# Optimization experiments

Measured on AMD Instinct MI355X. Metric: run time of the kernel, lower is better.

Reference implementation:

```python
"""Two post-norm (DeepNorm) hybrid layers of a flow-matching backbone over latent tokens.

Inputs:
  x      (BATCH, SEQ, D_MODEL)      noisy latent tokens, flattened grid t -> (t // GRID_W, t % GRID_W)
  c      (BATCH, D_MODEL)           per-sample conditioning vector (timestep + pooled condition)
  ctx    (BATCH, CTX_LEN, D_MODEL)  context tokens, an un-noised prefix passing through the same layers
  c_ctx  (D_MODEL,)                 learned constant conditioning vector used for the context tokens
  per-layer parameters stacked on a leading DEPTH axis.
Output:
  (BATCH, SEQ, D_MODEL) latent stream after DEPTH layers.

Each layer: adaLN modulation -> one combined input projection whose columns are split among three
parallel head groups (multi-head latent attention, differential attention, chunked spatial-gating MLP)
-> concatenation -> one output projection -> gated DeepNorm post-LayerNorm residual -> gated MLP with a
centred depthwise convolution -> gated DeepNorm post-LayerNorm residual.
Latent queries attend in one softmax over all context keys plus all latent keys; context queries attend to
context keys only. Context tokens carry no position; latent tokens use 2-D axial rotary positions.
"""
import math
import jax
import jax.numpy as jnp
from jax import lax

D_MODEL = 1024
BATCH = 2
SEQ = 8192
DEPTH = 2

CTX_LEN = 256
GRID_W = 64
D_MIX = D_MODEL
MLA_HEADS = 4
MLA_W = D_MIX // 2
MLA_DV = MLA_W // MLA_HEADS
MLA_NOPE = 128
MLA_ROPE = 64
Q_LORA = 384
KV_LORA = 256
DIFF_HEADS = 4
DIFF_W = D_MIX // 4
DIFF_DV = DIFF_W // DIFF_HEADS
DIFF_DQK = DIFF_DV // 2
CHUNK_W = D_MIX - MLA_W - DIFF_W
CHUNK_GROUPS = 4
CHUNK_GW = CHUNK_W // CHUNK_GROUPS
CHUNK = 128
D_FF = 2816
CONV_W = 3
Q_BLOCK = 128
ROPE_BASE = 10000.0
EPS = 1e-6
DN_ALPHA = (2 * DEPTH) ** 0.25
DN_BETA = (8 * DEPTH) ** -0.25
MLA_SCALE = (MLA_NOPE + MLA_ROPE) ** -0.5
DIFF_SCALE = DIFF_DQK ** -0.5
IN_SPLITS = [Q_LORA,
             Q_LORA + KV_LORA,
             Q_LORA + KV_LORA + MLA_ROPE,
             Q_LORA + KV_LORA + MLA_ROPE + DIFF_W,
             Q_LORA + KV_LORA + MLA_ROPE + 2 * DIFF_W,
             Q_LORA + KV_LORA + MLA_ROPE + 3 * DIFF_W]
IN_W = Q_LORA + KV_LORA + MLA_ROPE + 3 * DIFF_W + 2 * CHUNK_W


PARAM_NAMES = ["ada_w", "ada_b", "w_in", "mla_gq", "mla_wuq", "mla_gkv", "mla_wukv",
               "diff_lq1", "diff_lk1", "diff_lq2", "diff_lk2", "diff_subln_g",
               "sgu_ln_g", "sgu_ln_b", "sgu_ws", "sgu_bs", "w_o", "ln1_g", "ln1_b",
               "ffn_wup", "ffn_convw", "ffn_convb", "ffn_wdown", "ln2_g", "ln2_b"]


def layer_norm(x, g, b):
    xf = x.astype(jnp.float32)
    mu = jnp.mean(xf, -1, keepdims=True)
    var = jnp.mean(jnp.square(xf - mu), -1, keepdims=True)
    return ((xf - mu) * lax.rsqrt(var + EPS)).astype(x.dtype) * g + b


def rms_norm(x, g):
    xf = x.astype(jnp.float32)
    return (xf * lax.rsqrt(jnp.mean(xf * xf, -1, keepdims=True) + EPS)).astype(x.dtype) * g


def rope_1d(x, pos):
    n = x.shape[-1] // 2
    inv = ROPE_BASE ** (-jnp.arange(n, dtype=jnp.float32) / n)
    ang = pos.astype(jnp.float32)[:, None] * inv[None, :]
    cos = jnp.cos(ang)[None, :, None, :].astype(x.dtype)
    sin = jnp.sin(ang)[None, :, None, :].astype(x.dtype)
    x1, x2 = x[..., :n], x[..., n:]
    return jnp.concatenate([x1 * cos - x2 * sin, x2 * cos + x1 * sin], -1)


def axial_rope(x, rows, cols):
    half = x.shape[-1] // 2
    return jnp.concatenate([rope_1d(x[..., :half], rows), rope_1d(x[..., half:], cols)], -1)


def attention(q, k, v, scale):
    B, Sq, H, Dk = q.shape
    Dv = v.shape[-1]
    nblk = Sq // Q_BLOCK
    qb = jnp.moveaxis(q.reshape(B, nblk, Q_BLOCK, H, Dk), 1, 0)

    def one_block(qblk):
        s = jnp.einsum('bqhd,bkhd->bhqk', qblk, k).astype(jnp.float32) * scale
        p = jax.nn.softmax(s, axis=-1).astype(v.dtype)
        return jnp.einsum('bhqk,bkhd->bqhd', p, v)

    o = lax.map(one_block, qb)
    return jnp.moveaxis(o, 0, 1).reshape(B, Sq, H, Dv)


def project_stream(z, p, rows, cols):
    B, S, _ = z.shape
    if rows is None:
        rot = lambda t: t
    else:
        rot = lambda t: axial_rope(t, rows, cols)
    q_lat, kv_lat, k_r, dq, dk, dv, zch = jnp.split(z, IN_SPLITS, axis=-1)
    qm = (rms_norm(q_lat, p["mla_gq"]) @ p["mla_wuq"]).reshape(B, S, MLA_HEADS, MLA_NOPE + MLA_ROPE)
    qm = jnp.concatenate([qm[..., :MLA_NOPE], rot(qm[..., MLA_NOPE:])], -1)
    kvm = (rms_norm(kv_lat, p["mla_gkv"]) @ p["mla_wukv"]).reshape(B, S, MLA_HEADS, MLA_NOPE + MLA_DV)
    kr = rot(k_r[:, :, None, :])
    km = jnp.concatenate([kvm[..., :MLA_NOPE], jnp.broadcast_to(kr, (B, S, MLA_HEADS, MLA_ROPE))], -1)
    vm = kvm[..., MLA_NOPE:]

    def two_maps(t):
        t = t.reshape(B, S, DIFF_HEADS, 2, DIFF_DQK)
        return rot(jnp.swapaxes(t, 2, 3).reshape(B, S, 2 * DIFF_HEADS, DIFF_DQK))

    qd = two_maps(dq)
    kd = two_maps(dk)
    vd = jnp.tile(dv.reshape(B, S, DIFF_HEADS, DIFF_DV), (1, 1, 2, 1))
    return qm, km, vm, qd, kd, vd, zch


def chunk_mix(z, p):
    z = jax.nn.gelu(z)
    u, v = jnp.split(z, 2, axis=-1)
    v = layer_norm(v, p["sgu_ln_g"], p["sgu_ln_b"])
    B, S, _ = v.shape
    vg = v.reshape(B, S // CHUNK, CHUNK, CHUNK_GROUPS, CHUNK_GW)
    mixed = jnp.einsum('gpq,bnqgc->bnpgc', p["sgu_ws"], vg) + p["sgu_bs"].T[None, None, :, :, None]
    return u * mixed.reshape(B, S, CHUNK_W)


def mixer(h, hc, rows, cols, p, layer_idx, need_ctx):
    qm, km, vm, qd, kd, vd, zch = project_stream(h @ p["w_in"], p, rows, cols)
    qmc, kmc, vmc, qdc, kdc, vdc, zchc = project_stream(hc @ p["w_in"], p, None, None)
    lam_init = 0.8 - 0.6 * math.exp(-0.3 * layer_idx)
    lam = (jnp.exp(jnp.sum(p["diff_lq1"] * p["diff_lk1"]))
           - jnp.exp(jnp.sum(p["diff_lq2"] * p["diff_lk2"])) + lam_init)

    def merge(o_m, o_d, z_c):
        Bn, Sn = o_m.shape[:2]
        d = o_d[:, :, :DIFF_HEADS] - lam * o_d[:, :, DIFF_HEADS:]
        d = rms_norm(d, p["diff_subln_g"]) * (1.0 - lam_init)
        y = jnp.concatenate([o_m.reshape(Bn, Sn, MLA_W), d.reshape(Bn, Sn, DIFF_W), chunk_mix(z_c, p)], -1)
        return y @ p["w_o"]

    o_m = attention(qm, jnp.concatenate([kmc, km], 1), jnp.concatenate([vmc, vm], 1), MLA_SCALE)
    o_d = attention(qd, jnp.concatenate([kdc, kd], 1), jnp.concatenate([vdc, vd], 1), DIFF_SCALE)
    y = merge(o_m, o_d, zch)
    yc = None
    if need_ctx:
        yc = merge(attention(qmc, kmc, vmc, MLA_SCALE), attention(qdc, kdc, vdc, DIFF_SCALE), zchc)
    return y, yc


def dwconv3(h, w, b):
    hp = jnp.pad(h, ((0, 0), (1, 1), (0, 0)))
    return hp[:, :-2] * w[0] + hp[:, 1:-1] * w[1] + hp[:, 2:] * w[2] + b


def conv_ffn(h, p):
    u = dwconv3(h @ p["ffn_wup"], p["ffn_convw"], p["ffn_convb"])
    gate, val = jnp.split(u, 2, axis=-1)
    return (jax.nn.silu(gate) * val) @ p["ffn_wdown"]


def layer(x, xc, mod, modc, rows, cols, p, layer_idx, need_ctx):
    sh1, sc1, g1, sh2, sc2, g2 = jnp.split(mod, 6, axis=-1)
    csh1, csc1, cg1, csh2, csc2, cg2 = jnp.split(modc, 6, axis=-1)
    y, yc = mixer(x * (1.0 + sc1) + sh1, xc * (1.0 + csc1) + csh1, rows, cols, p, layer_idx, need_ctx)
    x = layer_norm(DN_ALPHA * x + g1 * y, p["ln1_g"], p["ln1_b"])
    x = layer_norm(DN_ALPHA * x + g2 * conv_ffn(x * (1.0 + sc2) + sh2, p), p["ln2_g"], p["ln2_b"])
    if need_ctx:
        xc = layer_norm(DN_ALPHA * xc + cg1 * yc, p["ln1_g"], p["ln1_b"])
        xc = layer_norm(DN_ALPHA * xc + cg2 * conv_ffn(xc * (1.0 + csc2) + csh2, p), p["ln2_g"], p["ln2_b"])
    return x, xc


def setup_inputs(seed: int = 0) -> dict:
    key = jax.random.key(seed)
    ks = iter(jax.random.split(key, 40))
    f32 = jnp.float32
    nrm = lambda shape, s: jax.random.normal(next(ks), shape, f32) * s
    gain = lambda shape: 1.0 + nrm(shape, 0.02)
    L = DEPTH
    return {
        "x": nrm((BATCH, SEQ, D_MODEL), 1.0),
        "c": nrm((BATCH, D_MODEL), 1.0),
        "ctx": nrm((BATCH, CTX_LEN, D_MODEL), 1.0),
        "c_ctx": nrm((D_MODEL,), 1.0),
        "ada_w": nrm((L, D_MODEL, 6 * D_MODEL), 0.5 * D_MODEL ** -0.5),
        "ada_b": nrm((L, 6 * D_MODEL), 0.02),
        "w_in": nrm((L, D_MODEL, IN_W), D_MODEL ** -0.5),
        "mla_gq": gain((L, Q_LORA)),
        "mla_wuq": nrm((L, Q_LORA, MLA_HEADS * (MLA_NOPE + MLA_ROPE)), Q_LORA ** -0.5),
        "mla_gkv": gain((L, KV_LORA)),
        "mla_wukv": nrm((L, KV_LORA, MLA_HEADS * (MLA_NOPE + MLA_DV)), KV_LORA ** -0.5),
        "diff_lq1": nrm((L, DIFF_DQK), 0.1),
        "diff_lk1": nrm((L, DIFF_DQK), 0.1),
        "diff_lq2": nrm((L, DIFF_DQK), 0.1),
        "diff_lk2": nrm((L, DIFF_DQK), 0.1),
        "diff_subln_g": gain((L, DIFF_DV)),
        "sgu_ln_g": gain((L, CHUNK_W)),
        "sgu_ln_b": nrm((L, CHUNK_W), 0.02),
        "sgu_ws": nrm((L, CHUNK_GROUPS, CHUNK, CHUNK), CHUNK ** -0.5),
        "sgu_bs": gain((L, CHUNK_GROUPS, CHUNK)),
        "w_o": nrm((L, D_MIX, D_MODEL), DN_BETA * D_MIX ** -0.5),
        "ln1_g": gain((L, D_MODEL)),
        "ln1_b": nrm((L, D_MODEL), 0.02),
        "ffn_wup": nrm((L, D_MODEL, 2 * D_FF), D_MODEL ** -0.5),
        "ffn_convw": nrm((L, CONV_W, 2 * D_FF), CONV_W ** -0.5),
        "ffn_convb": nrm((L, 2 * D_FF), 0.01),
        "ffn_wdown": nrm((L, D_FF, D_MODEL), DN_BETA * D_FF ** -0.5),
        "ln2_g": gain((L, D_MODEL)),
        "ln2_b": nrm((L, D_MODEL), 0.02),
    }


def reference(x, c, ctx, c_ctx, ada_w, ada_b, w_in, mla_gq, mla_wuq, mla_gkv, mla_wukv,
              diff_lq1, diff_lk1, diff_lq2, diff_lk2, diff_subln_g, sgu_ln_g, sgu_ln_b, sgu_ws, sgu_bs,
              w_o, ln1_g, ln1_b, ffn_wup, ffn_convw, ffn_convb, ffn_wdown, ln2_g, ln2_b):
    S = x.shape[1]
    ROWS = S // GRID_W
    rows = jnp.repeat(jnp.arange(ROWS, dtype=jnp.int32), GRID_W)
    cols = jnp.tile(jnp.arange(GRID_W, dtype=jnp.int32), ROWS)
    stacked = [ada_w, ada_b, w_in, mla_gq, mla_wuq, mla_gkv, mla_wukv,
               diff_lq1, diff_lk1, diff_lq2, diff_lk2, diff_subln_g,
               sgu_ln_g, sgu_ln_b, sgu_ws, sgu_bs, w_o, ln1_g, ln1_b,
               ffn_wup, ffn_convw, ffn_convb, ffn_wdown, ln2_g, ln2_b]
    s_c = jax.nn.silu(c)
    s_cc = jax.nn.silu(c_ctx)
    xc = ctx
    for l in range(DEPTH):
        p = {name: arr[l] for name, arr in zip(PARAM_NAMES, stacked)}
        mod = (s_c @ p["ada_w"] + p["ada_b"])[:, None, :]
        modc = (s_cc @ p["ada_w"] + p["ada_b"])[None, None, :]
        x, xc = layer(x, xc, mod, modc, rows, cols, p, l, l < DEPTH - 1)
    return x
```

## Files before the change

### kernel.hip

```cpp
#include <hip/hip_runtime.h>
#include <hip/hip_cooperative_groups.h>
#include <stdint.h>
#include <cstdio>
namespace cg = cooperative_groups;

typedef unsigned short bf16_t;
typedef short bf16x8 __attribute__((ext_vector_type(8)));
typedef float f32x16 __attribute__((ext_vector_type(16)));
typedef float f32x4 __attribute__((ext_vector_type(4)));
typedef float f32x2 __attribute__((ext_vector_type(2)));
typedef unsigned u32x4 __attribute__((ext_vector_type(4)));
typedef unsigned u32x2 __attribute__((ext_vector_type(2)));

constexpr int DM = 1024, NBATCH = 2, SEQ = 8192, CTX = 256, SB = SEQ + CTX  , T = NBATCH * SB  ;
constexpr int INW = 1984, DFF = 2816, NLAYER = 2;
constexpr int KP = 1088;
constexpr float EPS = 1e-6f;
constexpr float DN_ALPHA = 1.4142135623730951f;
constexpr float LOG2E = 1.4426950408889634f;
constexpr float QS_MLA = 0.07216878364870322f * LOG2E;
constexpr float QS_DIFF = 0.17677669529663687f * LOG2E;

constexpr size_t al256(size_t x) { return (x + 255) / 256 * 256; }
constexpr size_t W_IN = 0;
// ... 399 lines not shown
  bf16_t* VdT = (bf16_t*)(pp->ws + OFF_VDT); bf16_t* zc = (bf16_t*)(pp->ws + OFF_ZC);
  const f32x2* cs16 = (const f32x2*)(pp->ws + OFF_CS16); const f32x2* cs8 = (const f32x2*)(pp->ws + OFF_CS8);
  const int tid = get_tid(), lane = tid & 63, c31 = lane & 31, hi = lane >> 5;
  float* ut = (float*)lds;
  const bool xmap = gridDim.x == 256; const int xq = get_bid() & 7, xj = get_bid() >> 3;
  for (int it0 = get_bid(); it0 < 64 * 8 + 32; it0 += gridDim.x) {
    const int it = (xmap && it0 < 512) ? ((xq * 8 + (((it0 >> 8) * 32 + xj) >> 3)) << 3) + (xj & 7) : it0;
    const bool lat = it < 512; const int mi = it >> 3;
    const int mt = lat ? (mi >> 5) * 33 + 1 + (mi & 31) : ((it - 512) >> 4) * 33, nt2 = it & 7, ntc = (it - 512) & 15;
    const int row0 = mt * 256, b = mt / 33, j0 = row0 - b * SB; const bool isctx = !lat;
    auto post_nt = [&](int nt) {
    {
      const int cc = tid & 15, seg = 2 * nt + (cc >> 3), col = nt * 128 + cc * 8;
      if (seg < 31 && !(seg >= 19 && seg < 23)) {
#pragma unroll 2
        for (int i = 0; i < 8; ++i) {
          const int row = (tid >> 4) + 32 * i, t = row0 + row; const float* up = ut + row * 128 + cc * 8;
          f32x4 va = *(const f32x4*)up, vb = *(const f32x4*)(up + 4);
          if (seg < 10) { *(u32x4*)(zq + (size_t)t * 640 + col) = pack8f(va, vb);
            float ss = (va[0] * va[0] + va[1] * va[1]) + (va[2] * va[2] + va[3] * va[3]) + (vb[0] * vb[0] + vb[1] * vb[1]) + (vb[2] * vb[2] + vb[3] * vb[3]);
            ss += __shfl_xor(ss, 1); ss += __shfl_xor(ss, 2); ss += __shfl_xor(ss, 4);
            if ((cc & 7) == 0) atomicAdd((float*)(pp->ws + OFF_SSQ) + (size_t)t * 2 + (seg < 6 ? 0 : 1), ss); }
          else if (seg == 10) {
            if (!isctx) { const float* qp = ut + row * 128 + (cc ^ 2) * 8; const f32x4 pa = *(const f32x4*)qp, pb = *(const f32x4*)(qp + 4);
              const int ppos = j0 + row - CTX, pos = ((cc & 4) == 0) ? (ppos >> 6) : (ppos & 63);
              rope8(va, vb, pa, pb, cs16 + pos * 16 + (cc & 1) * 8, (cc & 2) != 0); }
            *(u32x4*)(Kr + (size_t)t * 64 + (cc & 7) * 8) = pack8f(va, vb);
          } else if (seg < 19) {
            if (!isctx) { const float* qp = ut + row * 128 + (cc ^ 1) * 8; const f32x4 pa = *(const f32x4*)qp, pb = *(const f32x4*)(qp + 4);
              const int ppos = j0 + row - CTX, pos = ((cc & 2) == 0) ? (ppos >> 6) : (ppos & 63);
              rope8(va, vb, pa, pb, cs8 + pos * 8, (cc & 1) != 0); }
            if (seg < 15) { va *= QS_DIFF; vb *= QS_DIFF; *(u32x4*)(Qd + (size_t)t * 256 + col - 704) = pack8f(va, vb); }
            else *(u32x4*)(Kd + (size_t)t * 256 + col - 960) = pack8f(va, vb);
          } else {
#pragma unroll
            for (int e = 0; e < 4; ++e) { va[e] = gelu_tanh(va[e]); vb[e] = gelu_tanh(vb[e]); }
            *(u32x4*)(zc + (size_t)t * 512 + col - 1472) = pack8f(va, vb);
          }
        }
      }
#pragma unroll
      for (int sh = 0; sh < 2; ++sh) { const int sg = 2 * nt + sh;
        if (sg >= 19 && sg < 23) store_transposed<64>(ut, sh * 64, VdT + (size_t)(b * 4 + (sg - 19)) * 64 * SB + j0, nullptr); }
    }
    };
    if (lat) { auto post = [&](int h) { post_nt(2 * nt2 + h); }; gemm_tile256b(A, KP, RowId{row0}, Bt, KP, nt2 * 256, DM, lds, post); }
    else {
      auto epi = [&](f32x16 (&acc)[2][2], int rbase, int cbase) { dump_tile(acc, rbase, cbase - ntc * 128, ut, c31, hi); };
      gemm_tile(A, KP, RowId{row0}, Bt, KP, ntc * 128, DM, lds, epi);
      __syncthreads(); post_nt(ntc); __syncthreads();
    }
  }
}

__device__ __forceinline__ void phase_up2(PP pp, int l, char* lds) {
  const bf16_t* zq = (const bf16_t*)(pp->ws + OFF_ZQ);
  const bf16_t* wl = (const bf16_t*)(pp->ws + OFF_W) + (size_t)l * W_LAYER;
  bf16_t* Qm = (bf16_t*)(pp->ws + OFF_QM); bf16_t* Km = (bf16_t*)(pp->ws + OFF_KM); bf16_t* VmT = (bf16_t*)(pp->ws + OFF_VMT);
  const bf16_t* zc = (const bf16_t*)(pp->ws + OFF_ZC); bf16_t* Y = (bf16_t*)(pp->ws + OFF_Y);
  const f32x2* cs16 = (const f32x2*)(pp->ws + OFF_CS16);
  const int tid = get_tid(), lane = tid & 63, wid = tid >> 6, c31 = lane & 31, hi = lane >> 5;
  float* rstd = (float*)(lds + LDS_RSTD);
  constexpr int N_UQ = 66 * 3, N_UKV = 66 * 4, N_CH = 132;
  const float* ssq = (const float*)(pp->ws + OFF_SSQ);
  for (int it = get_bid(); it < N_UQ + N_UKV; it += gridDim.x) {
    {
      const bool isq = it < N_UQ; const int q = isq ? it : it - N_UQ; const int nN = isq ? 3 : 4;
      const int mt = q / nN, nt2 = q % nN, row0 = mt * 256, b = mt / 33, j0 = row0 - b * SB; const bool isctx = (mt % 33) == 0;
      if (tid < 256) rstd[tid] = rsqrtf(ssq[(size_t)(row0 + tid) * 2 + (isq ? 0 : 1)] * (isq ? 1.f / 384.f : 1.f / 256.f) + EPS);
      float* ut = (float*)lds;
      auto post = [&](int h) {
        const int nt = 2 * nt2 + h;
        if (isq || (nt & 1) == 0) {
          const int cc = tid & 15, seg = 2 * nt + (cc >> 3), col = nt * 128 + cc * 8;
#pragma unroll 2
          for (int i = 0; i < 8; ++i) {
            const int row = (tid >> 4) + 32 * i, t = row0 + row; const float* up = ut + row * 128 + cc * 8; const float rs = rstd[row];
            f32x4 va = *(const f32x4*)up, vb = *(const f32x4*)(up + 4);
            if (isq) {
              if ((seg % 3) == 2 && !isctx) { const float* qp = ut + row * 128 + (cc ^ 2) * 8; const f32x4 pa = *(const f32x4*)qp, pb = *(const f32x4*)(qp + 4);
                const int ppos = j0 + row - CTX, pos = ((cc & 4) == 0) ? (ppos >> 6) : (ppos & 63);
                rope8(va, vb, pa, pb, cs16 + pos * 16 + (cc & 1) * 8, (cc & 2) != 0); }
              va *= rs * QS_MLA; vb *= rs * QS_MLA;
              *(u32x4*)(Qm + (size_t)t * 768 + col) = pack8f(va, vb);
            } else {
              va *= rs; vb *= rs;
              *(u32x4*)(Km + (size_t)t * 512 + (nt >> 1) * 128 + cc * 8) = pack8f(va, vb);
            }
          }
        } else {
          store_transposed<128>(ut, 0, VmT + (size_t)(b * 4 + (nt >> 1)) * 128 * SB + j0, rstd);
        }
      };
      gemm_tile256(isq ? zq : zq + 384, 640, RowId{row0}, isq ? wl + W_UQ : wl + W_UKV, isq ? 384 : 256, nt2 * 256, isq ? 384 : 256, lds, post);
    }
  }
  for (int it = (get_bid() + gridDim.x - ((N_UQ + N_UKV) % gridDim.x)) % gridDim.x; it < N_CH * 4; it += gridDim.x) {
    {
      const int ch = it >> 2, g0 = it & 3, t0 = ch * 128;
      float* st = (float*)lds;
      bf16_t* vT = (bf16_t*)(lds + 1024);
      if (tid < 256) {
        const int r = tid >> 1, hf = tid & 1; const bf16_t* rp = zc + (size_t)(t0 + r) * 512 + 256 + hf * 128;
        float s = 0.f, ss = 0.f;
        for (int i = 0; i < 16; ++i) { const u32x4 w = *(const u32x4*)(rp + i * 8);
#pragma unroll
          for (int e = 0; e < 4; ++e) { const float a = bflo(w[e]), c = bfhi(w[e]); s += a + c; ss += a * a + c * c; } }
        s += __shfl_xor(s, 1); ss += __shfl_xor(ss, 1);
        const float mu = s * (1.f / 256.f); const float var = fmaxf(ss * (1.f / 256.f) - mu * mu, 0.f);
        if (hf == 0) { st[2 * r] = mu; st[2 * r + 1] = rsqrtf(var + EPS); }
      }
      __syncthreads();
      const bf16_t* Ws = wl + W_SG;
      for (int g = g0; g < g0 + 1; ++g) {
        {
          const int r = tid >> 2, q4 = tid & 3; const bf16_t* rp = zc + (size_t)(t0 + r) * 512 + 256 + g * 64 + q4 * 16;
          const float mu = st[2 * r], rs = st[2 * r + 1];
          const float* lg = pp->sgu_ln_g + l * 256 + g * 64 + q4 * 16; const float* lb = pp->sgu_ln_b + l * 256 + g * 64 + q4 * 16;
#pragma unroll
          for (int i = 0; i < 2; ++i) { const u32x4 w = *(const u32x4*)(rp + i * 8);
#pragma unroll
            for (int e = 0; e < 4; ++e) { const int c = i * 8 + 2 * e;
              vT[(q4 * 16 + c) * 136 + r] = f2bf((bflo(w[e]) - mu) * rs * lg[c] + lb[c]);
              vT[(q4 * 16 + c + 1) * 136 + r] = f2bf((bfhi(w[e]) - mu) * rs * lg[c + 1] + lb[c + 1]); } }
        }
        __syncthreads();
        if (wid < 4) {
          f32x16 a0 = {}, a1 = {};
          const bf16_t* wrow = Ws + ((size_t)g * 128 + 32 * wid + c31) * 128 + hi * 8;
#pragma unroll
          for (int ks = 0; ks < 8; ++ks) {
            const bf16x8 a = *(const bf16x8*)(wrow + ks * 16);
            const bf16x8 b0 = *(const bf16x8*)((const char*)vT + (c31) * 272 + ks * 32 + hi * 16);
            const bf16x8 b1 = *(const bf16x8*)((const char*)vT + (32 + c31) * 272 + ks * 32 + hi * 16);
            a0 = __builtin_amdgcn_mfma_f32_32x32x16_bf16(a, b0, a0, 0, 0, 0);
            a1 = __builtin_amdgcn_mfma_f32_32x32x16_bf16(a, b1, a1, 0, 0, 0);
          }
#pragma unroll
          for (int r = 0; r < 16; ++r) { const int pr = 32 * wid + crow(r, hi); const float bs = pp->sgu_bs[(l * 4 + g) * 128 + pr];
            const size_t t = (size_t)(t0 + pr);
            const float u0 = bf2f(zc[t * 512 + g * 64 + c31]), u1 = bf2f(zc[t * 512 + g * 64 + 32 + c31]);
            Y[t * KP + 768 + g * 64 + c31] = f2bf(u0 * (a0[r] + bs)); Y[t * KP + 768 + g * 64 + 32 + c31] = f2bf(u1 * (a1[r] + bs)); }
        }
        __syncthreads();
      }
    }
  }
}

__device__ __forceinline__ bf16x8 pack8(const f32x16& pv, int base) {
  u32x4 w; w[0] = cvtpk(pv[base], pv[base + 1]); w[1] = cvtpk(pv[base + 2], pv[base + 3]); w[2] = cvtpk(pv[base + 4], pv[base + 5]); w[3] = cvtpk(pv[base + 6], pv[base + 7]);
  return *(bf16x8*)&w;
}
__device__ __forceinline__ bf16x8 ld_vfrag(const char* base) { return *(const bf16x8*)base; }
__device__ __forceinline__ int kperm(int r) { return (r & ~12) | ((r & 4) << 1) | ((r & 8) >> 1); }

constexpr int MLA_KS = 400, MLA_KBYTES = 64 * MLA_KS, VT_S = 144, MLA_VBYTES = 128 * VT_S, MLA_STAGE = MLA_KBYTES + MLA_VBYTES;
constexpr int DF_KS = 144, DF_KBYTES = 64 * DF_KS, DF_VBYTES = 64 * VT_S, DF_STAGE = DF_KBYTES + DF_VBYTES;

template <int NKS>
__device__ __forceinline__ f32x16 qk_tile(const char* krow, const bf16x8* qf, const f32x16& negm) {
  f32x16 p = __builtin_amdgcn_mfma_f32_32x32x16_bf16(*(const bf16x8*)krow, qf[0], negm, 0, 0, 0);
#pragma unroll
  for (int ks = 1; ks < NKS; ++ks) p = __builtin_amdgcn_mfma_f32_32x32x16_bf16(*(const bf16x8*)(krow + ks * 32), qf[ks], p, 0, 0, 0);
  return p;
}
template <int NOB>
__device__ __forceinline__ void sm_pv(f32x16& p, const char* vrow, f32x16& negm, float& m, f32x16& lacc, f32x16* oT, bool first, f32x16* pend) {
  float pm = p[0];
#pragma unroll
  for (int r = 1; r < 16; ++r) pm = fmaxf(pm, p[r]);
  if (first || !__all(pm <= 8.f)) {
    const float pmx = fmaxf(pm, __shfl_xor(pm, 32));
    const float d = first ? pmx : fmaxf(pmx, 0.f);
    if (!first) { const float alpha = fexp2(-d); lacc *= alpha;
#pragma unroll
      for (int nb = 0; nb < NOB; ++nb) oT[nb] *= alpha; }
    m += d;
#pragma unroll
    for (int r = 0; r < 16; ++r) { negm[r] = -m; p[r] -= d; }
    if (pend) {
#pragma unroll
      for (int r = 0; r < 16; ++r) (*pend)[r] -= d; }
  }
#pragma unroll
  for (int r = 0; r < 16; ++r) p[r] = fexp2(p[r]);
  const bf16x8 pb0 = pack8(p, 0), pb1 = pack8(p, 8);
  const bf16x8 ones = {0x3F80, 0x3F80, 0x3F80, 0x3F80, 0x3F80, 0x3F80, 0x3F80, 0x3F80};
  lacc = __builtin_amdgcn_mfma_f32_32x32x16_bf16(ones, pb0, lacc, 0, 0, 0);
  lacc = __builtin_amdgcn_mfma_f32_32x32x16_bf16(ones, pb1, lacc, 0, 0, 0);
#pragma unroll
  for (int nb = 0; nb < NOB; ++nb) {
    oT[nb] = __builtin_amdgcn_mfma_f32_32x32x16_bf16(ld_vfrag(vrow + nb * 32 * VT_S), pb0, oT[nb], 0, 0, 0);
    oT[nb] = __builtin_amdgcn_mfma_f32_32x32x16_bf16(ld_vfrag(vrow + nb * 32 * VT_S + 32), pb1, oT[nb], 0, 0, 0);
  }
}

template <int NOB, int VS = VT_S>
__device__ __forceinline__ void sm_pv_sv(f32x16& p, const char* vrow, f32x16& negm, float& m, float& l, f32x16* oT, bool first) {
  float pm = p[0];
#pragma unroll
  for (int r = 1; r < 16; ++r) pm = fmaxf(pm, p[r]);
  if (first || !__all(pm <= 8.f)) {
    const float pmx = fmaxf(pm, __shfl_xor(pm, 32));
    const float d = first ? pmx : fmaxf(pmx, 0.f);
    if (!first) { const float alpha = fexp2(-d); l *= alpha;
#pragma unroll
      for (int nb = 0; nb < NOB; ++nb) oT[nb] *= alpha; }
    m += d;
#pragma unroll
    for (int r = 0; r < 16; ++r) { negm[r] = -m; p[r] -= d; }
  }
  float ps = 0.f;
#pragma unroll
  for (int r = 0; r < 16; ++r) { p[r] = fexp2(p[r]); ps += p[r]; }
  l += ps;
  const bf16x8 pb0 = pack8(p, 0), pb1 = pack8(p, 8);
#pragma unroll
  for (int nb = 0; nb < NOB; ++nb) {
    oT[nb] = __builtin_amdgcn_mfma_f32_32x32x16_bf16(ld_vfrag(vrow + nb * 32 * VS), pb0, oT[nb], 0, 0, 0);
    oT[nb] = __builtin_amdgcn_mfma_f32_32x32x16_bf16(ld_vfrag(vrow + nb * 32 * VS + 32), pb1, oT[nb], 0, 0, 0);
  }
}

template <int NOB>
__device__ __forceinline__ void sm_pv_valu(f32x16& p, const char* vrow, float& m, float& l, f32x16* oT, bool first) {
  float pm = p[0];
#pragma unroll
  for (int r = 1; r < 16; ++r) pm = fmaxf(pm, p[r]);
  if (first || !__all(pm <= m + 8.f)) {
    const float pmx = fmaxf(pm, __shfl_xor(pm, 32));
    const float mn = first ? pmx : fmaxf(m, pmx);
    if (!first) { const float alpha = fexp2(m - mn); l *= alpha;
#pragma unroll
      for (int nb = 0; nb < NOB; ++nb) oT[nb] *= alpha; }
    m = mn;
  }
  float ps = 0.f;
#pragma unroll
  for (int r = 0; r < 16; ++r) { p[r] = fexp2(p[r] - m); ps += p[r]; }
  l += ps;
  const bf16x8 pb0 = pack8(p, 0), pb1 = pack8(p, 8);
#pragma unroll
  for (int nb = 0; nb < NOB; ++nb) {
    oT[nb] = __builtin_amdgcn_mfma_f32_32x32x16_bf16(ld_vfrag(vrow + nb * 32 * VT_S), pb0, oT[nb], 0, 0, 0);
    oT[nb] = __builtin_amdgcn_mfma_f32_32x32x16_bf16(ld_vfrag(vrow + nb * 32 * VT_S + 32), pb1, oT[nb], 0, 0, 0);
  }
}

__device__ __forceinline__ void attn_mla_item(PP pp, int b, int h, int tq0, int NT, char* lds) {
  const bf16_t* Qm = (const bf16_t*)(pp->ws + OFF_QM); const bf16_t* Km = (const bf16_t*)(pp->ws + OFF_KM); const bf16_t* Kr = (const bf16_t*)(pp->ws + OFF_KR);
  const bf16_t* VmT = (const bf16_t*)(pp->ws + OFF_VMT) + (size_t)(b * 4 + h) * 128 * SB; bf16_t* Y = (bf16_t*)(pp->ws + OFF_Y);
  const int tid = get_tid(), lane = tid & 63, wid = tid >> 6, c31 = lane & 31, hi = lane >> 5;
  const int tk0 = b * SB;
  bf16x8 qf[12];
  { const bf16_t* qp = Qm + (size_t)(tq0 + 32 * wid + c31) * 768 + h * 192 + hi * 8;
#pragma unroll
    for (int ks = 0; ks < 12; ++ks) qf[ks] = *(const bf16x8*)(qp + ks * 16); }
  f32x16 oT[4];
#pragma unroll
  for (int nb = 0; nb < 4; ++nb)
#pragma unroll
    for (int r = 0; r < 16; ++r) oT[nb][r] = 0.f;
  float m = 0.f, l = 0.f; f32x16 negm;
#pragma unroll
  for (int r = 0; r < 16; ++r) negm[r] = 0.f;
  u32x4 rk0, rk1, rk2, rv0, rv1;
  int kkey[3], kc[3];
#pragma unroll
  for (int i = 0; i < 3; ++i) { const int id = tid + 512 * i; kkey[i] = id / 24; kc[i] = id % 24; }
  const int vdv0 = tid >> 3, vkc = tid & 7;
#define A_KSRC(i, key0) (kc[i] < 16 ? Km + (size_t)(tk0 + (key0) + kkey[i]) * 512 + h * 128 + kc[i] * 8 : Kr + (size_t)(tk0 + (key0) + kkey[i]) * 64 + (kc[i] - 16) * 8)
#define A_LOAD(key0) do { rk0 = *(const u32x4*)A_KSRC(0, key0); rk1 = *(const u32x4*)A_KSRC(1, key0); rk2 = *(const u32x4*)A_KSRC(2, key0); \
    rv0 = *(const u32x4*)(VmT + (size_t)vdv0 * SB + (key0) + vkc * 8); rv1 = *(const u32x4*)(VmT + (size_t)(vdv0 + 64) * SB + (key0) + vkc * 8); } while (0)
#define A_STORE(s) do { char* kb_ = lds + (s) * MLA_STAGE; char* vb_ = kb_ + MLA_KBYTES; \
    *(u32x4*)(kb_ + kkey[0] * MLA_KS + kc[0] * 16) = rk0; *(u32x4*)(kb_ + kkey[1] * MLA_KS + kc[1] * 16) = rk1; *(u32x4*)(kb_ + kkey[2] * MLA_KS + kc[2] * 16) = rk2; \
    { char* d_ = vb_ + vdv0 * VT_S + vkc * 16; *(u32x4*)d_ = rv0; *(u32x4*)(d_ + 64 * VT_S) = rv1; } } while (0)
  A_LOAD(0); A_STORE(0); __syncthreads();
  for (int t = 0; t < NT; ++t) {
    const int s = t & 1;
    if (t + 1 < NT) A_LOAD((t + 1) * 64);
    const char* kb = lds + s * MLA_STAGE; const char* vb = kb + MLA_KBYTES;
    const char* ka = kb + kperm(c31) * MLA_KS + hi * 16; const char* va = vb + c31 * VT_S + hi * 16;
    f32x16 pa = qk_tile<12>(ka, qf, negm);
    sm_pv_sv<4>(pa, va, negm, m, l, oT, t == 0);
    f32x16 pbb = qk_tile<12>(ka + 32 * MLA_KS, qf, negm);
    sm_pv_sv<4>(pbb, va + 64, negm, m, l, oT, false);
    if (t + 1 < NT) A_STORE(s ^ 1);
    __syncthreads();
  }
#undef A_KSRC
#undef A_LOAD
#undef A_STORE
  l += __shfl_xor(l, 32);
  const float il = 1.f / l;
  bf16_t* yp = Y + (size_t)(tq0 + 32 * wid + c31) * KP + h * 128;
#pragma unroll
  for (int nb = 0; nb < 4; ++nb)
#pragma unroll
    for (int i4 = 0; i4 < 4; ++i4) { u32x2 w; w[0] = cvtpk(oT[nb][4 * i4] * il, oT[nb][4 * i4 + 1] * il); w[1] = cvtpk(oT[nb][4 * i4 + 2] * il, oT[nb][4 * i4 + 3] * il);
      *(u32x2*)(yp + 32 * nb + 8 * i4 + 4 * hi) = w; }
}

__device__ __forceinline__ void attn_diff_item(PP pp, int l, int b, int h, int tq0, int NT, float lam, float lam_init, char* lds) {
  const bf16_t* Qd = (const bf16_t*)(pp->ws + OFF_QD); const bf16_t* Kd = (const bf16_t*)(pp->ws + OFF_KD);
  const bf16_t* VdT = (const bf16_t*)(pp->ws + OFF_VDT) + (size_t)(b * 4 + h) * 64 * SB; bf16_t* Y = (bf16_t*)(pp->ws + OFF_Y);
  const int tid = get_tid(), lane = tid & 63, wid = tid >> 6, c31 = lane & 31, hi = lane >> 5;
  const int tk0 = b * SB;
  bf16x8 qf[2][2];
  { const bf16_t* qp = Qd + (size_t)(tq0 + 32 * wid + c31) * 256 + h * 64 + hi * 8;
#pragma unroll
    for (int mp = 0; mp < 2; ++mp)
#pragma unroll
      for (int ks = 0; ks < 2; ++ks) qf[mp][ks] = *(const bf16x8*)(qp + mp * 32 + ks * 16); }
  f32x16 oA[2], oB[2];
#pragma unroll
  for (int nb = 0; nb < 2; ++nb)
#pragma unroll
    for (int r = 0; r < 16; ++r) { oA[nb][r] = 0.f; oB[nb][r] = 0.f; }
  float mA = 0.f, mB = 0.f, lA = 0.f, lB = 0.f; f32x16 negA, negB;
#pragma unroll
  for (int r = 0; r < 16; ++r) { negA[r] = 0.f; negB[r] = 0.f; }
  constexpr int DV2S = 272, D2K = 128 * DF_KS, D2STAGE = D2K + 64 * DV2S;
  u32x4 rk, rk2, rv, rv2;
  const int kkey = tid >> 3, kch = tid & 7;
#define D_LOAD(key0) do { const bf16_t* kp_ = Kd + (size_t)(tk0 + (key0) + kkey) * 256 + h * 64 + kch * 8; rk = *(const u32x4*)kp_; rk2 = *(const u32x4*)(kp_ + 64 * 256); \
    const bf16_t* vp_ = VdT + (size_t)kkey * SB + (key0) + kch * 8; rv = *(const u32x4*)vp_; rv2 = *(const u32x4*)(vp_ + 64); } while (0)
#define D_STORE(s) do { char* kb_ = lds + (s) * D2STAGE; char* vb_ = kb_ + D2K; *(u32x4*)(kb_ + kkey * DF_KS + kch * 16) = rk; *(u32x4*)(kb_ + (kkey + 64) * DF_KS + kch * 16) = rk2; \
    *(u32x4*)(vb_ + kkey * DV2S + kch * 16) = rv; *(u32x4*)(vb_ + kkey * DV2S + 128 + kch * 16) = rv2; } while (0)
  const int NT2 = NT >> 1;
  D_LOAD(0); D_STORE(0); __syncthreads();
  for (int t = 0; t < NT2; ++t) {
    const int s = t & 1;
    if (t + 1 < NT2) D_LOAD((t + 1) * 128);
    const char* kb = lds + s * D2STAGE; const char* vb = kb + D2K;
#pragma unroll
    for (int sub = 0; sub < 2; ++sub) {
      const char* ka = kb + (kperm(c31) + 64 * sub) * DF_KS + hi * 16; const char* va = vb + c31 * DV2S + hi * 16 + 128 * sub;
      const bool f0 = (t == 0) && (sub == 0);
      f32x16 pA0 = qk_tile<2>(ka, qf[0], negA);
      f32x16 pB0 = qk_tile<2>(ka + 64, qf[1], negB);
      sm_pv_sv<2, DV2S>(pA0, va, negA, mA, lA, oA, f0);
      f32x16 pA1 = qk_tile<2>(ka + 32 * DF_KS, qf[0], negA);
      sm_pv_sv<2, DV2S>(pB0, va, negB, mB, lB, oB, f0);
      f32x16 pB1 = qk_tile<2>(ka + 32 * DF_KS + 64, qf[1], negB);
      sm_pv_sv<2, DV2S>(pA1, va + 64, negA, mA, lA, oA, false);
      sm_pv_sv<2, DV2S>(pB1, va + 64, negB, mB, lB, oB, false);
    }
    if (t + 1 < NT2) D_STORE(s ^ 1);
    __syncthreads();
  }
#undef D_LOAD
#undef D_STORE
  lA += __shfl_xor(lA, 32); lB += __shfl_xor(lB, 32);
  const float ia = 1.f / lA, ib = lam / lB;
  float ss = 0.f;
#pragma unroll
  for (int nb = 0; nb < 2; ++nb)
#pragma unroll
    for (int r = 0; r < 16; ++r) { const float d = oA[nb][r] * ia - oB[nb][r] * ib; oA[nb][r] = d; ss += d * d; }
  ss += __shfl_xor(ss, 32);
  const float rs = rsqrtf(ss * (1.f / 64.f) + EPS) * (1.f - lam_init);
  const float* g = pp->subln_g + l * 64;
  bf16_t* yp = Y + (size_t)(tq0 + 32 * wid + c31) * KP + 512 + h * 64;
#pragma unroll
  for (int nb = 0; nb < 2; ++nb)
#pragma unroll
    for (int i4 = 0; i4 < 4; ++i4) { const int dv = 32 * nb + 8 * i4 + 4 * hi; const f32x4 gg = *(const f32x4*)(g + dv);
      u32x2 w; w[0] = cvtpk(oA[nb][4 * i4] * rs * gg[0], oA[nb][4 * i4 + 1] * rs * gg[1]); w[1] = cvtpk(oA[nb][4 * i4 + 2] * rs * gg[2], oA[nb][4 * i4 + 3] * rs * gg[3]);
      *(u32x2*)(yp + dv) = w; }
}

__device__ __forceinline__ void phase_attn(PP pp, int l, bool need_ctx, char* lds) {
  const int n_items = 256 + (need_ctx ? 8 : 0);
  for (int it = get_bid(); it < n_items; it += gridDim.x) {
    const int bh = it & 7, b = bh >> 2, h = bh & 3; const bool lat = it < 256;
    attn_mla_item(pp, b, h, lat ? b * SB + CTX + (it >> 3) * 256 : b * SB, lat ? SB / 64 : CTX / 64, lds);
  }
  float d1 = 0.f, d2 = 0.f;
#pragma unroll 1
  for (int i = 0; i < 32; ++i) { d1 += pp->lq1[l * 32 + i] * pp->lk1[l * 32 + i]; d2 += pp->lq2[l * 32 + i] * pp->lk2[l * 32 + i]; }
  const float lam_init = 0.8f - 0.6f * __expf(-0.3f * (float)l);
  const float lam = __expf(d1) - __expf(d2) + lam_init;
  for (int it = get_bid(); it < n_items + 8; it += gridDim.x) {
    if (it >= 256 && it < 264) continue;
    const int bh = it & 7, b = bh >> 2, h = bh & 3; const bool lat = it < 256;
    attn_diff_item(pp, l, b, h, lat ? b * SB + CTX + (it >> 3) * 256 : b * SB, lat ? SB / 64 : CTX / 64, lam, lam_init, lds);
  }
}

__device__ __forceinline__ void phase_res_gemm(PP pp, int l, const bf16_t* A, int K, int ld, const bf16_t* Bt, int gchunk, bool skip_ctx, char* lds) {
  const float* mod = (const float*)(pp->ws + OFF_MOD) + (size_t)l * 3 * 6144;
  const int tid = get_tid(), lane = tid & 63, c31 = lane & 31, hi = lane >> 5;
  float* ut = (float*)lds;
  for (int it0 = get_bid(); it0 < 64 * 4; it0 += gridDim.x) {
    const int it = gridDim.x == 256 ? (((it0 & 7) * 8 + (it0 >> 5)) << 2) + ((it0 >> 3) & 3) : it0;
    const int mi = it >> 2, nt2 = it & 3, mt = (mi >> 5) * 33 + 1 + (mi & 31), row0 = mt * 256, b = mt / 33;
    const float* gv = mod + (size_t)b * 6144 + gchunk * 1024;
    auto post = [&](int h) {
      const int cc = tid & 15, col = nt2 * 256 + h * 128 + cc * 8;
      const f32x4 g0 = *(const f32x4*)(gv + col), g1 = *(const f32x4*)(gv + col + 4);
#pragma unroll 2
      for (int i = 0; i < 8; ++i) {
        const int row = (tid >> 4) + 32 * i; const float* up = ut + row * 128 + cc * 8;
        float* xp = xrow(pp, row0 + row) + col;
        const f32x4 ua = *(const f32x4*)up, ub = *(const f32x4*)(up + 4);
        f32x4 xa = *(const f32x4*)xp, xb = *(const f32x4*)(xp + 4);
        xa = xa * DN_ALPHA + g0 * ua; xb = xb * DN_ALPHA + g1 * ub;
        *(f32x4*)xp = xa; *(f32x4*)(xp + 4) = xb;
      }
    };
    gemm_tile256b(A, ld, RowId{row0}, Bt, ld, nt2 * 256, K, lds, post);
  }
  if (!skip_ctx) {
    const float* gv = mod + (size_t)2 * 6144 + gchunk * 1024;
    const int Kc = K >> 2;
    for (int it = get_bid(); it < 64; it += gridDim.x) {
      const int sp = it & 3, nt = (it >> 2) & 7, row0 = (it >> 5) * 33 * 256;
      auto epi = [&](f32x16 (&acc)[2][2], int rbase, int cbase) {
#pragma unroll
        for (int mb = 0; mb < 2; ++mb)
#pragma unroll
          for (int nb = 0; nb < 2; ++nb) { const int col = cbase + 32 * nb + c31; const float g = gv[col];
#pragma unroll
            for (int r = 0; r < 16; ++r) atomicAdd(xrow(pp, row0 + rbase + 32 * mb + crow(r, hi)) + col, g * acc[mb][nb][r]); }
      };
      gemm_tile(A + sp * Kc, ld, RowId{row0}, Bt + sp * Kc, ld, nt * 128, Kc, lds, epi);
    }
  }
}

__device__ __forceinline__ void phase_ffn_up(PP pp, int l, char* lds) {
  const bf16_t* A = (const bf16_t*)(pp->ws + OFF_HMOD);
  const bf16_t* Bt = (const bf16_t*)(pp->ws + OFF_W) + (size_t)l * W_LAYER + W_UP;
  bf16_t* A2 = (bf16_t*)(pp->ws + OFF_A2);
  const float* cw = pp->ffn_convw + (size_t)l * 3 * 5632; const float* cb = pp->ffn_convb + (size_t)l * 5632;
  const int tid = get_tid(), lane = tid & 63, c31 = lane & 31, hi = lane >> 5;
  float* ut = (float*)lds;
  const bool xmap = gridDim.x == 256; const int xq = get_bid() & 7, xj = get_bid() >> 3;
  const int n_it = xmap ? 6 * 32 : 67 * 22;
  for (int it = xmap ? xj : get_bid(); it < n_it; it += xmap ? 32 : gridDim.x) {
    int mt, nt2;
    if (xmap) { mt = 4 * (it / 11) + (xq >> 1); nt2 = 11 * (xq & 1) + it % 11; if (mt >= 67) continue; }
    else { mt = it / 22; nt2 = it % 22; }
    const int o0 = mt * 254;
    auto post = [&](int h) {
      const int nt = 2 * nt2 + h;
    {
      const int fp = tid & 31, rg = tid >> 5, f = nt * 64 + 2 * fp;
      const int cg = (fp >> 4) * 64 + ((2 * fp) & 31), cv = cg + 32;
      const f32x2 wg0 = *(const f32x2*)(cw + f), wg1 = *(const f32x2*)(cw + 5632 + f), wg2 = *(const f32x2*)(cw + 2 * 5632 + f), bg = *(const f32x2*)(cb + f);
      const f32x2 wv0 = *(const f32x2*)(cw + DFF + f), wv1 = *(const f32x2*)(cw + 5632 + DFF + f), wv2 = *(const f32x2*)(cw + 2 * 5632 + DFF + f), bv = *(const f32x2*)(cb + DFF + f);
      int i0 = rg * 16; int i1 = i0 + 16; if (i0 < 1) i0 = 1; if (i1 > 255) i1 = 255;
      if (i1 > T - (o0 - 1)) i1 = T - (o0 - 1);
      f32x2 gp = *(const f32x2*)(ut + (i0 - 1) * 128 + cg), gc = *(const f32x2*)(ut + i0 * 128 + cg);
      f32x2 vp = *(const f32x2*)(ut + (i0 - 1) * 128 + cv), vc = *(const f32x2*)(ut + i0 * 128 + cv);
      int t = o0 - 1 + i0; int j = t % SB;
      bf16_t* dst = A2 + (size_t)t * DFF + f;
      for (int i = i0; i < i1; ++i) {
        const f32x2 gn = *(const f32x2*)(ut + (i + 1) * 128 + cg), vn = *(const f32x2*)(ut + (i + 1) * 128 + cv);
        f32x2 gate = wg1 * gc + bg, val = wv1 * vc + bv;
        if (j != 0 && j != CTX) { gate += wg0 * gp; val += wv0 * vp; }
        if (j != CTX - 1 && j != SB - 1) { gate += wg2 * gn; val += wv2 * vn; }
        *(unsigned*)dst = cvtpk(silu_f(gate[0]) * val[0], silu_f(gate[1]) * val[1]);
        dst += DFF; j = (j == SB - 1) ? 0 : j + 1;
        gp = gc; gc = gn; vp = vc; vc = vn;
      }
    }
    };
    gemm_tile256b(A, KP, RowHalo{o0 - 1}, Bt, KP, nt2 * 256, DM, lds, post);
  }
}


#define XB_TMO      128
#define XB_XCNT(j)  (256  + 64 * (j))
#define XB_XSUB(j)  (1280 + 64 * (j))
#define XB_XGEN(j)  (2304 + 64 * (j))
#define XB_TOP      3328
#define XB_TOPGEN   3392
#define XCD_BAR_WORDS 3456
#define XB_SPIN_CAP (1u << 18)
#define LAS __attribute__((address_space(3)))

__device__ __forceinline__ unsigned xb_ld(unsigned* p)              { return __hip_atomic_load(p, __ATOMIC_RELAXED, __HIP_MEMORY_SCOPE_AGENT); }
__device__ __forceinline__ unsigned xb_add(unsigned* p, unsigned v) { return __hip_atomic_fetch_add(p, v, __ATOMIC_RELAXED, __HIP_MEMORY_SCOPE_AGENT); }
__device__ __forceinline__ unsigned xb_xcc_id() { return (unsigned)__builtin_amdgcn_s_getreg((3 << 11) | 20) & 0xFu; }
#define XB_SPIN(cond, bar) do { unsigned _sp = 0; while (cond) { __builtin_amdgcn_s_sleep(1); \
    if ((++_sp & 255u) == 0u) { if (xb_ld(&(bar)[XB_TMO])) break; if (_sp > XB_SPIN_CAP) { atomicAdd(&(bar)[XB_TMO], 1u); break; } } } } while (0)

struct XcdBarrier {
    unsigned* bar; unsigned x;
    volatile LAS unsigned* st;
};

__device__ __forceinline__ XcdBarrier xcd_barrier_post(unsigned* bar, volatile LAS unsigned* st) {
    XcdBarrier b; b.bar = bar; b.x = xb_xcc_id(); b.st = st;
    if (get_tid() == 0) (void)xb_add(&bar[XB_XCNT(b.x)], 1u);
    return b;
}
__device__ __forceinline__ void xcd_barrier_complete(unsigned* bar, unsigned x, unsigned& nloc, unsigned& nx) {
    const unsigned G = gridDim.x * gridDim.y * gridDim.z;
    unsigned sum, cnt, mine, sp = 0u;
    for (;;) {
        sum = 0u; cnt = 0u; mine = 0u;
#pragma unroll
        for (unsigned j = 0; j < 16; ++j) { const unsigned c = xb_ld(&bar[XB_XCNT(j)]); sum += c; cnt += (c > 0u) ? 1u : 0u; mine = (j == x) ? c : mine; }
        if (sum == G) break;
        __builtin_amdgcn_s_sleep(1);
        if ((++sp & 255u) == 0u) { if (xb_ld(&bar[XB_TMO])) break; if (sp > XB_SPIN_CAP) { atomicAdd(&bar[XB_TMO], 1u); break; } }
    }
    nloc = mine > 0u ? mine : 1u; nx = cnt > 0u ? cnt : 1u;
}

__device__ __forceinline__ void xcd_barrier(const XcdBarrier& b) {
    asm volatile("s_waitcnt vmcnt(0)" ::: "memory");
    __syncthreads();
    if (get_tid() == 0) {
        unsigned* bar = b.bar;
        __builtin_amdgcn_s_waitcnt(0);
        unsigned nloc = b.st[0], nx = b.st[1];
        if (nloc == 0u) { xcd_barrier_complete(bar, b.x, nloc, nx); b.st[0] = nloc; b.st[1] = nx; }
        const unsigned old = xb_add(&bar[XB_XSUB(b.x)], 1u);
        const unsigned gen = old / nloc;
        if (old + 1u == (gen + 1u) * nloc) {
            __builtin_amdgcn_fence(__ATOMIC_RELEASE, "agent");
            asm volatile("s_waitcnt vmcnt(0)" ::: "memory");
            const unsigned og = xb_add(&bar[XB_TOP], 1u);
            const unsigned tg = og / nx;
            if (og + 1u == (tg + 1u) * nx) xb_add(&bar[XB_TOPGEN], 1u);
            else XB_SPIN(xb_ld(&bar[XB_TOPGEN]) == tg, bar);
            __builtin_amdgcn_fence(__ATOMIC_ACQUIRE, "agent");
            xb_add(&bar[XB_XGEN(b.x)], 1u);
            asm volatile("s_waitcnt vmcnt(0)" ::: "memory");
        } else {
            XB_SPIN(xb_ld(&bar[XB_XGEN(b.x)]) == gen, bar);
            __builtin_amdgcn_fence(__ATOMIC_ACQUIRE, "agent");
            asm volatile("s_waitcnt vmcnt(0)" ::: "memory");
        }
    }
    __syncthreads();
}

constexpr size_t OFF_BAR = OFF_END;
constexpr int LDS_XB = 3 * 49152 + 1024;
__device__ __forceinline__ void grid_bar(PP pp, char* lds) {
  XcdBarrier b; b.bar = (unsigned*)(pp->ws + OFF_BAR); b.x = xb_xcc_id(); b.st = (volatile LAS unsigned*)(lds + LDS_XB);
  xcd_barrier(b);
}
__global__ void __launch_bounds__(512) fwd_megakernel(Params p_arg) {
  extern __shared__ __attribute__((aligned(16))) char lds[];
  cg::grid_group grid = cg::this_grid();
  PP pp = (PP)__builtin_amdgcn_kernarg_segment_ptr();
  { const int t0_ = get_tid(); if (t0_ < 4) ((volatile LAS unsigned*)(lds + LDS_XB))[t0_] = 0u; }
  __syncthreads();
  (void)xcd_barrier_post((unsigned*)(pp->ws + OFF_BAR), (volatile LAS unsigned*)(lds + LDS_XB));
  grid.sync();
  phase0(launder(pp), lds);
  grid_bar(launder(pp), lds);
  row_pass(launder(pp), 0, nullptr, nullptr, 0, 0, 1, true, false, NLAYER > 1);
  grid_bar(launder(pp), lds);
#pragma unroll 1
  for (int l = 0; l < NLAYER; ++l) {
    const bool last = (l == NLAYER - 1);
    const bf16_t* wl = (const bf16_t*)(pp->ws + OFF_W) + (size_t)l * W_LAYER;
    phase_win(launder(pp), l, lds);
    grid_bar(launder(pp), lds);
    phase_up2(launder(pp), l, lds);
    grid_bar(launder(pp), lds);
    phase_attn(launder(pp), l, !last, lds);
    grid_bar(launder(pp), lds);
    phase_res_gemm(launder(pp), l, (const bf16_t*)(pp->ws + OFF_Y), 1024, KP, wl + W_O, 2, last, lds);
    grid_bar(launder(pp), lds);
    row_pass(launder(pp), 1, pp->ln1_g + l * DM, pp->ln1_b + l * DM, l, 3, 4, true, last, !last);
    grid_bar(launder(pp), lds);
    phase_ffn_up(launder(pp), l, lds);
    grid_bar(launder(pp), lds);
    phase_res_gemm(launder(pp), l, (const bf16_t*)(pp->ws + OFF_A2), DFF, DFF, wl + W_DN, 5, last, lds);
    grid_bar(launder(pp), lds);
    row_pass(launder(pp), 1, pp->ln2_g + l * DM, pp->ln2_b + l * DM, l + 1, 0, 1, !last, last, l + 2 < NLAYER);
    if (!last) grid_bar(launder(pp), lds);
  }
}

extern "C" void kernel_launch(void* const* d_in, const int* in_sizes, int n_in, void* d_out, int out_size, void* d_ws, size_t ws_size, hipStream_t stream) {
  static int grid_blocks = 0;
  if (!grid_blocks) {
    int dev = 0, cus = 0, per_cu = 0;
    hipGetDevice(&dev);
    hipDeviceGetAttribute(&cus, hipDeviceAttributeMultiprocessorCount, dev);
    hipFuncSetAttribute((const void*)fwd_megakernel, hipFuncAttributeMaxDynamicSharedMemorySize, LDS_BYTES);
    hipOccupancyMaxActiveBlocksPerMultiprocessor(&per_cu, fwd_megakernel, 512, LDS_BYTES);
    if (per_cu < 1) { fprintf(stderr, "occupancy query returned %d\n", per_cu); per_cu = 1; }
    if (per_cu > 1) per_cu = 1;
    grid_blocks = cus * per_cu;
  }
  Params p{};
  const float** f = (const float**)&p;
  for (int i = 0; i < 29; ++i) f[i] = (const float*)d_in[i];
  p.out = (float*)d_out; p.ws = (char*)d_ws;
  (void)hipMemsetAsync((char*)d_ws + OFF_BAR, 0, XCD_BAR_WORDS * sizeof(unsigned), stream);
  void* args[] = {&p};
  hipError_t e = hipLaunchCooperativeKernel((void*)fwd_megakernel, dim3(grid_blocks), dim3(512), args, LDS_BYTES, stream);
  if (e != hipSuccess) fprintf(stderr, "cooperative launch failed: %s (grid %d)\n", hipGetErrorString(e), grid_blocks);
}
```

Measured before the change: 2.764 ms.

## Stream MLA attention K/V tiles into LDS via direct global-to-LDS DMA triple buffering

Adds a new MLA attention item that loads K (nope+rope) and transposed V tiles with global_load_lds directly into LDS, using a three-stage ring with vmcnt waits and a single barrier per tile. This replaces the register-staged double-buffered load/store path. The aim is to remove the VGPR round trip and the extra LDS store instructions, and to overlap loads two tiles ahead. The cost is more LDS per stage, which may reduce occupancy, and hand-written waitcnt logic that is fragile.

Result: no change. 2.716 ms (-1.7%).

```diff
diff --git a/kernel.hip b/kernel.hip
--- a/kernel.hip
+++ b/kernel.hip
@@ -725,6 +725,90 @@
       *(u32x2*)(yp + 32 * nb + 8 * i4 + 4 * hi) = w; }
 }
 
+constexpr int MD_K = 64 * 384, MD_STAGE = MD_K + 128 * 128;
+__device__ __forceinline__ void attn_mla_item_dma(PP pp, int b, int h, int tq0, int NT, char* lds) {
+  const bf16_t* Qm = (const bf16_t*)(pp->ws + OFF_QM); const bf16_t* Km = (const bf16_t*)(pp->ws + OFF_KM); const bf16_t* Kr = (const bf16_t*)(pp->ws + OFF_KR);
+  const bf16_t* VmT = (const bf16_t*)(pp->ws + OFF_VMT) + (size_t)(b * 4 + h) * 128 * SB; bf16_t* Y = (bf16_t*)(pp->ws + OFF_Y);
+  const int tid = get_tid(), lane = tid & 63, wid = tid >> 6, c31 = lane & 31, hi = lane >> 5;
+  const int tk0 = b * SB;
+  bf16x8 qf[12];
+  { const bf16_t* qp = Qm + (size_t)(tq0 + 32 * wid + c31) * 768 + h * 192 + hi * 8;
+#pragma unroll
+    for (int ks = 0; ks < 12; ++ks) qf[ks] = *(const bf16x8*)(qp + ks * 16); }
+  f32x16 oT[4];
+#pragma unroll
+  for (int nb = 0; nb < 4; ++nb)
+#pragma unroll
+    for (int r = 0; r < 16; ++r) oT[nb][r] = 0.f;
+  float m = 0.f, l = 0.f; f32x16 negm;
+#pragma unroll
+  for (int r = 0; r < 16; ++r) negm[r] = 0.f;
+  const bf16_t* kp0; const bf16_t* kp1; const bf16_t* kp2; int ks0, ks1, ks2;
+#define MD_KPTR(i, P, S) do { const int sl_ = tid + 512 * (i), key_ = sl_ / 24, pc_ = sl_ % 24, c_ = (pc_ & ~7) | ((pc_ & 7) ^ ((key_ >> 1) & 7)); \
+    if (c_ < 16) { P = Km + (size_t)(tk0 + key_) * 512 + h * 128 + c_ * 8; S = 512; } else { P = Kr + (size_t)(tk0 + key_) * 64 + (c_ - 16) * 8; S = 64; } } while (0)
+  MD_KPTR(0, kp0, ks0); MD_KPTR(1, kp1, ks1); MD_KPTR(2, kp2, ks2);
+#undef MD_KPTR
+  const int vdv = tid >> 3, vc = (tid & 7) ^ ((vdv >> 1) & 7);
+  const bf16_t* vp0 = VmT + (size_t)vdv * SB + vc * 8; const bf16_t* vp1 = vp0 + (size_t)64 * SB;
+#define MD_DMA(gp, lp) __builtin_amdgcn_global_load_lds((const unsigned*)(gp), (__attribute__((address_space(3))) unsigned*)(lp), 16, 0, 0)
+#define MD_ISSUE(st, key0) do { char* sb_ = lds + (st) * MD_STAGE + tid * 16; \
+    MD_DMA(kp0 + (size_t)(key0) * ks0, sb_); MD_DMA(kp1 + (size_t)(key0) * ks1, sb_ + 8192); MD_DMA(kp2 + (size_t)(key0) * ks2, sb_ + 16384); \
+    MD_DMA(vp0 + (key0), sb_ + MD_K); MD_DMA(vp1 + (key0), sb_ + MD_K + 8192); } while (0)
+  const int kr = kperm(c31), fk = (kr >> 1) & 7, gk = fk >> 1, ek = (hi ^ (fk & 1)) << 4;
+  const int ko0 = kr * 384 + (((0 ^ gk) << 5) | ek), ko1 = kr * 384 + (((1 ^ gk) << 5) | ek), ko2 = kr * 384 + (((2 ^ gk) << 5) | ek), ko3 = kr * 384 + (((3 ^ gk) << 5) | ek);
+  const int fv = (c31 >> 1) & 7, gv = fv >> 1, ev = (hi ^ (fv & 1)) << 4;
+  const int vo0 = c31 * 128 + (((0 ^ gv) << 5) | ev), vo1 = c31 * 128 + (((1 ^ gv) << 5) | ev), vo2 = c31 * 128 + (((2 ^ gv) << 5) | ev), vo3 = c31 * 128 + (((3 ^ gv) << 5) | ev);
+#define MD_QK(P, KB) do { P = __builtin_amdgcn_mfma_f32_32x32x16_bf16(*(const bf16x8*)((KB) + ko0), qf[0], negm, 0, 0, 0); \
+    P = __builtin_amdgcn_mfma_f32_32x32x16_bf16(*(const bf16x8*)((KB) + ko1), qf[1], P, 0, 0, 0); \
+    P = __builtin_amdgcn_mfma_f32_32x32x16_bf16(*(const bf16x8*)((KB) + ko2), qf[2], P, 0, 0, 0); \
+    P = __builtin_amdgcn_mfma_f32_32x32x16_bf16(*(const bf16x8*)((KB) + ko3), qf[3], P, 0, 0, 0); \
+    P = __builtin_amdgcn_mfma_f32_32x32x16_bf16(*(const bf16x8*)((KB) + 128 + ko0), qf[4], P, 0, 0, 0); \
+    P = __builtin_amdgcn_mfma_f32_32x32x16_bf16(*(const bf16x8*)((KB) + 128 + ko1), qf[5], P, 0, 0, 0); \
+    P = __builtin_amdgcn_mfma_f32_32x32x16_bf16(*(const bf16x8*)((KB) + 128 + ko2), qf[6], P, 0, 0, 0); \
+    P = __builtin_amdgcn_mfma_f32_32x32x16_bf16(*(const bf16x8*)((KB) + 128 + ko3), qf[7], P, 0, 0, 0); \
+    P = __builtin_amdgcn_mfma_f32_32x32x16_bf16(*(const bf16x8*)((KB) + 256 + ko0), qf[8], P, 0, 0, 0); \
+    P = __builtin_amdgcn_mfma_f32_32x32x16_bf16(*(const bf16x8*)((KB) + 256 + ko1), qf[9], P, 0, 0, 0); \
+    P = __builtin_amdgcn_mfma_f32_32x32x16_bf16(*(const bf16x8*)((KB) + 256 + ko2), qf[10], P, 0, 0, 0); \
+    P = __builtin_amdgcn_mfma_f32_32x32x16_bf16(*(const bf16x8*)((KB) + 256 + ko3), qf[11], P, 0, 0, 0); } while (0)
+#define MD_SMPV(P, VB, VO_A, VO_B, FIRST) do { \
+    float pm_ = P[0]; _Pragma("unroll") for (int r = 1; r < 16; ++r) pm_ = fmaxf(pm_, P[r]); \
+    if ((FIRST) || !__all(pm_ <= 8.f)) { const float pmx_ = fmaxf(pm_, __shfl_xor(pm_, 32)); const float d_ = (FIRST) ? pmx_ : fmaxf(pmx_, 0.f); \
+      if (!(FIRST)) { const float al_ = fexp2(-d_); l *= al_; _Pragma("unroll") for (int nb = 0; nb < 4; ++nb) oT[nb] *= al_; } \
+      m += d_; _Pragma("unroll") for (int r = 0; r < 16; ++r) { negm[r] = -m; P[r] -= d_; } } \
+    float ps_ = 0.f; _Pragma("unroll") for (int r = 0; r < 16; ++r) { P[r] = fexp2(P[r]); ps_ += P[r]; } l += ps_; \
+    const bf16x8 pb0_ = pack8(P, 0), pb1_ = pack8(P, 8); \
+    _Pragma("unroll") for (int nb = 0; nb < 4; ++nb) oT[nb] = __builtin_amdgcn_mfma_f32_32x32x16_bf16(*(const bf16x8*)((VB) + nb * 4096 + (VO_A)), pb0_, oT[nb], 0, 0, 0); \
+    _Pragma("unroll") for (int nb = 0; nb < 4; ++nb) oT[nb] = __builtin_amdgcn_mfma_f32_32x32x16_bf16(*(const bf16x8*)((VB) + nb * 4096 + (VO_B)), pb1_, oT[nb], 0, 0, 0); } while (0)
+  MD_ISSUE(0, 0);
+  if (NT > 1) MD_ISSUE(1, 64);
+  int st = 0, st2 = 2;
+  for (int t = 0; t < NT; ++t) {
+    if (t + 1 < NT) asm volatile("s_waitcnt vmcnt(5)" ::: "memory"); else asm volatile("s_waitcnt vmcnt(0)" ::: "memory");
+    __builtin_amdgcn_s_barrier();
+    if (t + 2 < NT) MD_ISSUE(st2, (t + 2) * 64);
+    const char* kb = lds + st * MD_STAGE; const char* vb = kb + MD_K;
+    f32x16 pa, pbb;
+    MD_QK(pa, kb);
+    MD_SMPV(pa, vb, vo0, vo1, t == 0);
+    MD_QK(pbb, kb + 32 * 384);
+    MD_SMPV(pbb, vb, vo2, vo3, false);
+    st = st == 2 ? 0 : st + 1; st2 = st2 == 2 ? 0 : st2 + 1;
+  }
+#undef MD_DMA
+#undef MD_ISSUE
+#undef MD_QK
+#undef MD_SMPV
+  __syncthreads();
+  l += __shfl_xor(l, 32);
+  const float il = 1.f / l;
+  bf16_t* yp = Y + (size_t)(tq0 + 32 * wid + c31) * KP + h * 128;
+#pragma unroll
+  for (int nb = 0; nb < 4; ++nb)
+#pragma unroll
+    for (int i4 = 0; i4 < 4; ++i4) { u32x2 w; w[0] = cvtpk(oT[nb][4 * i4] * il, oT[nb][4 * i4 + 1] * il); w[1] = cvtpk(oT[nb][4 * i4 + 2] * il, oT[nb][4 * i4 + 3] * il);
+      *(u32x2*)(yp + 32 * nb + 8 * i4 + 4 * hi) = w; }
+}
+
 __device__ __forceinline__ void attn_diff_item(PP pp, int l, int b, int h, int tq0, int NT, float lam, float lam_init, char* lds) {
   const bf16_t* Qd = (const bf16_t*)(pp->ws + OFF_QD); const bf16_t* Kd = (const bf16_t*)(pp->ws + OFF_KD);
   const bf16_t* VdT = (const bf16_t*)(pp->ws + OFF_VDT) + (size_t)(b * 4 + h) * 64 * SB; bf16_t* Y = (bf16_t*)(pp->ws + OFF_Y);
@@ -798,7 +882,7 @@
   const int n_items = 256 + (need_ctx ? 8 : 0);
   for (int it = get_bid(); it < n_items; it += gridDim.x) {
     const int bh = it & 7, b = bh >> 2, h = bh & 3; const bool lat = it < 256;
-    attn_mla_item(pp, b, h, lat ? b * SB + CTX + (it >> 3) * 256 : b * SB, lat ? SB / 64 : CTX / 64, lds);
+    attn_mla_item_dma(pp, b, h, lat ? b * SB + CTX + (it >> 3) * 256 : b * SB, lat ? SB / 64 : CTX / 64, lds);
   }
   float d1 = 0.f, d2 = 0.f;
 #pragma unroll 1
```
